# Performance work log

Hardware: AMD Instinct MI355X
Metric: run time of the kernel (lower is better)

Reference implementation:

```python
"""Hybrid bidirectional encoder block: parallel retention + short gated convolution branches.

One layer: h = RMSNorm(x). A single combined input projection of h yields the
columns for both mixers (retention q/k/v and SiLU gate; short-conv B, C, x and
SiLU gate) plus two per-channel merge-gate logits of width D_MODEL.
  Branch A: bidirectional multi-scale retention (RetNet) in chunkwise-recurrent
            form, rotary on q/k, learned per-head decay per direction, forward
            scan (inclusive of the diagonal) + backward scan (strict), summed,
            per-head RMS group norm, times SiLU gate.
  Branch B: y = B * conv3_centred(C * x_in), depthwise width-3, times SiLU gate.
Each branch is projected to D_MODEL, merged with sigmoid gates, then one output
projection; residual add. Final RMSNorm.
Input x: (BATCH, SEQ, D_MODEL) float32. Output: (BATCH, SEQ, D_MODEL).
"""
import jax, jax.numpy as jnp
from jax import lax
import numpy as np

D_MODEL = 2048
BATCH = 2
SEQ = 16384
DEPTH = 1

RET_HEADS = 8
RET_QK_DIM = 128
RET_V_DIM = 128
RET_QK_WIDTH = RET_HEADS * RET_QK_DIM
RET_WIDTH = RET_HEADS * RET_V_DIM
CONV_WIDTH = D_MODEL // 2
CONV_K = 3
CHUNK = 128
N_BRANCH = 2
ROPE_BASE = 10000.0
EPS = 1e-6
COL_SIZES = (RET_QK_WIDTH, RET_QK_WIDTH, RET_WIDTH, RET_WIDTH,
             CONV_WIDTH, CONV_WIDTH, CONV_WIDTH, CONV_WIDTH,
             N_BRANCH * D_MODEL)
COL_SPLITS = tuple(int(c) for c in np.cumsum(COL_SIZES)[:-1])
IN_COLS = int(sum(COL_SIZES))
BRANCH_WIDTH = RET_WIDTH


def rmsnorm(x, gain):
    xf = x.astype(jnp.float32)
    y = xf * lax.rsqrt(jnp.mean(xf * xf, axis=-1, keepdims=True) + EPS)
    return (y * gain.astype(jnp.float32)).astype(x.dtype)


def rotary(x):
    s, dh = x.shape[1], x.shape[-1]
    pos = jnp.arange(s, dtype=jnp.float32)
    inv_freq = ROPE_BASE ** (-jnp.arange(0, dh, 2, dtype=jnp.float32) / dh)
    ang = pos[:, None] * inv_freq[None, :]
    cos = jnp.cos(ang)[None, :, None, :]
    sin = jnp.sin(ang)[None, :, None, :]
    xf = x.astype(jnp.float32)
    x1, x2 = jnp.split(xf, 2, axis=-1)
    return jnp.concatenate([x1 * cos - x2 * sin, x2 * cos + x1 * sin], axis=-1)


def retention_dir(q, k, v, log_gamma, strict):
    """One-direction chunkwise retention: o_n = sum_{m<=n (or m<n)} gamma^(n-m) (q_n.k_m) v_m.
    q, k: (B, H, S, Dk); v: (B, H, S, Dv); log_gamma: (H,) float32."""
    b, h, s, dk = q.shape
    dv = v.shape[-1]
    n = s // CHUNK
    qc = q.reshape(b, h, n, CHUNK, dk)
    kc = k.reshape(b, h, n, CHUNK, dk)
    vc = v.reshape(b, h, n, CHUNK, dv)
    pos = jnp.arange(CHUNK, dtype=jnp.float32)
    diff = pos[:, None] - pos[None, :]
    mask = (diff > 0) if strict else (diff >= 0)
    lg = log_gamma[:, None, None]
    decay = jnp.where(mask[None], jnp.exp(jnp.where(mask, diff, 0.0)[None] * lg), 0.0)
    scores = jnp.einsum('bhncd,bhnld->bhncl', qc, kc) * decay[None, :, None]
    intra = jnp.einsum('bhncl,bhnle->bhnce', scores, vc)
    k_w = jnp.exp((CHUNK - pos)[None, :] * log_gamma[:, None])
    kv = jnp.einsum('bhncd,hc,bhnce->bhnde', kc, k_w, vc)
    chunk_decay = jnp.exp(CHUNK * log_gamma)[None, :, None, None]

    def step(state, kv_n):
        return chunk_decay * state + kv_n, state

    _, states = lax.scan(step, jnp.zeros((b, h, dk, dv), jnp.float32), jnp.moveaxis(kv, 2, 0))
    states = jnp.moveaxis(states, 0, 2)
    q_w = jnp.exp(pos[None, :] * log_gamma[:, None])
    cross = jnp.einsum('bhncd,hc,bhnde->bhnce', qc, q_w, states)
    return (intra + cross).reshape(b, h, s, dv)


def bidirectional_retention(q, k, v, logit_fwd, logit_bwd):
    lg_f = jax.nn.log_sigmoid(logit_fwd.astype(jnp.float32))
    lg_b = jax.nn.log_sigmoid(logit_bwd.astype(jnp.float32))
    fwd = retention_dir(q, k, v, lg_f, strict=False)
    flip = lambda t: jnp.flip(t, axis=2)
    bwd = flip(retention_dir(flip(q), flip(k), flip(v), lg_b, strict=True))
    return fwd + bwd


def short_conv_centred(u, w):
    rhs = w[:, None, :].astype(u.dtype)
    return lax.conv_general_dilated(
        u, rhs, window_strides=(1,), padding=[(CONV_K // 2, CONV_K // 2)],
        dimension_numbers=('NWC', 'WIO', 'NWC'), feature_group_count=u.shape[-1])


def setup_inputs(seed: int = 0) -> dict:
    key = jax.random.key(seed)
    ks = jax.random.split(key, 12)
    f32 = jnp.float32
    x = jax.random.normal(ks[0], (BATCH, SEQ, D_MODEL), f32)
    norm_gain = 1.0 + 0.02 * jax.random.normal(ks[1], (DEPTH, D_MODEL), f32)
    w_in = jax.random.normal(ks[2], (DEPTH, D_MODEL, IN_COLS), f32) * D_MODEL ** -0.5
    base_logit = jnp.log(2.0 ** (5.0 + jnp.arange(RET_HEADS, dtype=f32)) - 1.0)
    decay_logit_fwd = base_logit[None] + 0.1 * jax.random.normal(ks[3], (DEPTH, RET_HEADS), f32)
    decay_logit_bwd = base_logit[None] + 0.1 * jax.random.normal(ks[4], (DEPTH, RET_HEADS), f32)
    ret_gn_gain = 1.0 + 0.02 * jax.random.normal(ks[5], (DEPTH, RET_WIDTH), f32)
    conv_w = jax.random.normal(ks[6], (DEPTH, CONV_K, CONV_WIDTH), f32) * CONV_K ** -0.5
    w_branch = jax.random.normal(ks[7], (DEPTH, N_BRANCH, BRANCH_WIDTH, D_MODEL), f32) * BRANCH_WIDTH ** -0.5
    w_out = jax.random.normal(ks[8], (DEPTH, D_MODEL, D_MODEL), f32) * D_MODEL ** -0.5
    final_gain = 1.0 + 0.02 * jax.random.normal(ks[9], (D_MODEL,), f32)
    return {"x": x, "norm_gain": norm_gain, "w_in": w_in,
            "decay_logit_fwd": decay_logit_fwd, "decay_logit_bwd": decay_logit_bwd,
            "ret_gn_gain": ret_gn_gain, "conv_w": conv_w, "w_branch": w_branch,
            "w_out": w_out, "final_gain": final_gain}


def reference(x, norm_gain, w_in, decay_logit_fwd, decay_logit_bwd, ret_gn_gain,
              conv_w, w_branch, w_out, final_gain):
    b, s, _ = x.shape
    for layer in range(DEPTH):
        h = rmsnorm(x, norm_gain[layer])
        proj = jnp.einsum('bsd,df->bsf', h, w_in[layer])
        q, k, v, g_ret, c_b, c_c, c_x, g_conv, merge_logits = jnp.split(proj, COL_SPLITS, axis=-1)

        q = rotary(q.reshape(b, s, RET_HEADS, RET_QK_DIM))
        k = rotary(k.reshape(b, s, RET_HEADS, RET_QK_DIM)) * (RET_QK_DIM ** -0.5)
        v = v.reshape(b, s, RET_HEADS, RET_V_DIM).astype(jnp.float32)
        to_bhsd = lambda t: jnp.transpose(t, (0, 2, 1, 3))
        o = bidirectional_retention(to_bhsd(q), to_bhsd(k), to_bhsd(v),
                                    decay_logit_fwd[layer], decay_logit_bwd[layer])
        o = jnp.transpose(o, (0, 2, 1, 3))
        o = o * lax.rsqrt(jnp.mean(o * o, axis=-1, keepdims=True) + EPS)
        o = o.reshape(b, s, RET_WIDTH) * ret_gn_gain[layer].astype(jnp.float32)
        branch_ret = (o * jax.nn.silu(g_ret.astype(jnp.float32))).astype(x.dtype)

        conv = short_conv_centred(c_c * c_x, conv_w[layer])
        branch_conv = c_b * conv * jax.nn.silu(g_conv)

        branches = jnp.stack([branch_ret, branch_conv], axis=2)
        up = jnp.einsum('bsnf,nfd->bsnd', branches, w_branch[layer])
        gates = jax.nn.sigmoid(merge_logits.reshape(b, s, N_BRANCH, D_MODEL))
        merged = jnp.sum(gates * up, axis=2)
        out = jnp.einsum('bsd,de->bse', merged, w_out[layer])
        x = x + out.astype(x.dtype)
    return rmsnorm(x, final_gain)
```

## Files before the change

kernel.hip:

```cpp
#include <hip/hip_runtime.h>
#include <hip/hip_cooperative_groups.h>
#include <cstdio>
namespace cg = cooperative_groups;

#define LAS __attribute__((address_space(3)))
typedef unsigned short bf16_t;
typedef short bf16x8 __attribute__((ext_vector_type(8)));
typedef float f32x4 __attribute__((ext_vector_type(4)));
typedef unsigned u32x4 __attribute__((ext_vector_type(4)));
typedef unsigned u32x2 __attribute__((ext_vector_type(2)));

constexpr int T_TOK = 32768, DM = 2048, SEQ = 16384, NCOL = 12288;
constexpr size_t MiB = 1ull << 20;
constexpr size_t WS_H = 0, WS_KV = 0, WS_WIN = 128 * MiB, WS_WB = 176 * MiB, WS_WO = 184 * MiB, WS_COS = 192 * MiB, WS_SIN = 196 * MiB,
                 WS_Q = 200 * MiB, WS_K = 264 * MiB, WS_MERGED = 200 * MiB, WS_V = 328 * MiB, WS_SG = 392 * MiB, WS_UW = 456 * MiB, WS_ST = 456 * MiB,
                 WS_GATE = 584 * MiB, WS_BR = 840 * MiB, WS_SSQ = 968 * MiB, WS_END = 972 * MiB;
constexpr int LDS_BYTES = 147456;
constexpr int TS = 136;

struct Params {
    const float* x; const float* norm_gain; const float* w_in; const float* lg_f; const float* lg_b; const float* gn_gain;
    const float* conv_w; const float* w_branch; const float* w_out; const float* final_gain; float* out; unsigned char* ws;
};

typedef __bf16 bf16x2_t __attribute__((ext_vector_type(2)));
typedef float f32x2_t __attribute__((ext_vector_type(2)));
__device__ __forceinline__ unsigned cvt_pk_bf16(float lo, float hi) { f32x2_t v = {lo, hi}; bf16x2_t b = __builtin_convertvector(v, bf16x2_t); return __builtin_bit_cast(unsigned, b); }
__device__ __forceinline__ bf16_t f2bf(float f) { unsigned u = __float_as_uint(f); u += 0x7FFFu + ((u >> 16) & 1u); return (bf16_t)(u >> 16); }
__device__ __forceinline__ float bf_lo(unsigned w) { return __uint_as_float(w << 16); }
__device__ __forceinline__ float bf_hi(unsigned w) { return __uint_as_float(w & 0xffff0000u); }
__device__ __forceinline__ float sigmoidf_(float x) { return __builtin_amdgcn_rcpf(1.0f + __expf(-x)); }
__device__ __forceinline__ float log2_sigmoid(float x) { return -log1pf(expf(-x)) * 1.4426950408889634f; }

namespace pg8 {
constexpr int BM = 256, BK = 64, HALF = 128, HTB = HALF * BK * 2, STAGE_BYTES = 8 * HTB, NXCD = 8, WGM = 8;
__host__ __device__ __forceinline__ int lds_byte(int r, int c) { const int st = (r >> 4) * 2 + (c >> 5), rr = r & 15, cc = c & 31, ob = rr * 64 + cc * 2; return st * 1024 + (ob ^ (((ob >> 9) & 1) << 5)); }
__host__ __device__ __forceinline__ void stage_rc(int b, int& R, int& C) { const int st = b / 1024, sb = b % 1024, swz = sb ^ (((sb >> 9) & 1) << 5); R = (st >> 1) * 16 + swz / 64; C = (st & 1) * 32 + (swz % 64) / 2; }
__host__ __device__ __forceinline__ int perm32(int rho) { const int n = rho >> 4, i = rho & 15; return 8 * (i >> 2) + 4 * n + (i & 3); }

struct Unit { int pm, pn, z; };
struct Gemm { const bf16_t* A; const bf16_t* Bt; int M, N, K; size_t zA, zB; };

struct Order {
    int nM, nN, nwg, G, c, zsh;
    __device__ void init(int M, int N, int G_, int c_, int zsh_) { nM = M / BM; nN = N / BM; nwg = nM * nN; G = G_; c = c_; zsh = zsh_; }
    __device__ bool next(int i, Unit& u) const {
        const int ti = i >> zsh; u.z = i & ((1 << zsh) - 1);
        const long L = (long)ti * G + c; if (L >= nwg) return false;
        int wgid = (int)L; { const int q = nwg / NXCD, r = nwg % NXCD, xcd = wgid % NXCD, off = wgid / NXCD; wgid = (xcd < r ? xcd * (q + 1) : r * (q + 1) + (xcd - r) * q) + off; }
        const int nig = WGM * nN, gid = wgid / nig, fm = gid * WGM, gsz = (nM - fm) < WGM ? (nM - fm) : WGM;
        u.pm = fm + ((wgid % nig) % gsz); u.pn = (wgid % nig) / gsz; return true;
    }
};

template <class Epi>
__device__ __forceinline__ void gemm_phase(LAS unsigned char* lds, const Gemm g, const Order& S, const Epi& E) {
    const int tid = threadIdx.x, wid = __builtin_amdgcn_readfirstlane(tid >> 6), lane = tid & 63, wr = wid >> 2, wc = wid & 3, fr = lane & 15, fq = lane >> 4;
    const int K = g.K, nt = K / BK;
    unsigned voffA[2], voffB[2];
#pragma unroll
    for (int i = 0; i < 2; ++i) { int R, C; stage_rc(tid * 16 + i * 8192, R, C); const int Rb = Epi::PERM ? ((R & ~31) + perm32(R & 31)) : R;
        voffA[i] = (unsigned)(R * K + C) * 2u; voffB[i] = (unsigned)(Rb * K + C) * 2u; }
    const size_t kstep = (size_t)(BK * 2);
    const size_t hstep = (size_t)HALF * K * 2;
    const size_t tstep = 2 * hstep;
    const unsigned ldsw = (unsigned)wid * 1024u;
    const int aoff = lds_byte(wr * 64 + fr, fq * 8), boff = lds_byte(wc * 32 + fr, fq * 8);
#define PG8_SA(b, h) (((b) * 2 + (h)) * HTB)
#define PG8_SB(b, h) ((4 + (b) * 2 + (h)) * HTB)
#define PG8_STAGE(bufoff, gbase, voff) do { _Pragma("unroll") for (int _i = 0; _i < 2; ++_i) \
        __builtin_amdgcn_global_load_lds((const unsigned*)((const char*)(gbase) + (voff)[_i]), (LAS unsigned*)(lds + (bufoff) + ldsw + _i * 8192), 16, 0, 0); } while (0)
#define PG8_LDA(dst, b, h) do { _Pragma("unroll") for (int m = 0; m < 4; ++m) _Pragma("unroll") for (int k = 0; k < 2; ++k) dst[m][k] = *(const LAS bf16x8*)(lds + PG8_SA(b, h) + aoff + m * 2048 + k * 1024); } while (0)
#define PG8_LDB(dst, b, h) do { _Pragma("unroll") for (int n = 0; n < 2; ++n) _Pragma("unroll") for (int k = 0; k < 2; ++k) dst[n][k] = *(const LAS bf16x8*)(lds + PG8_SB(b, h) + boff + n * 2048 + k * 1024); } while (0)
#define PG8_MMA(ai, bj, At, Bt) do { __builtin_amdgcn_s_setprio(1); _Pragma("unroll") for (int m = 0; m < 4; ++m) _Pragma("unroll") for (int n = 0; n < 2; ++n) _Pragma("unroll") for (int k = 0; k < 2; ++k) \
        acc[ai][bj][m][n] = __builtin_amdgcn_mfma_f32_16x16x32_bf16(Bt[n][k], At[m][k], acc[ai][bj][m][n], 0, 0, 0); __builtin_amdgcn_s_setprio(0); } while (0)
#define PG8_WAIT_V(n) asm volatile("s_waitcnt vmcnt(" #n ")" ::: "memory")
#define PG8_WAIT_L(n) asm volatile("s_waitcnt lgkmcnt(" #n ")" ::: "memory")
#define PG8_BAR __builtin_amdgcn_s_barrier()
#define PG8_SCHED __builtin_amdgcn_sched_barrier(0)
    Unit cur, nxt; int ui = 0;
    if (!S.next(0, cur)) return;
    f32x4 acc[2][2][4][2];
#pragma unroll
    for (int a = 0; a < 2; ++a)
#pragma unroll
        for (int b = 0; b < 2; ++b)
#pragma unroll
            for (int m = 0; m < 4; ++m)
#pragma unroll
                for (int n = 0; n < 2; ++n) acc[a][b][m][n] = (f32x4){0.f, 0.f, 0.f, 0.f};
    bf16x8 At[4][2], B0[2][2], B1[2][2];
    const char* cA = (const char*)g.A + (size_t)cur.pm * tstep + (size_t)cur.z * g.zA; const char* cB = (const char*)g.Bt + (size_t)cur.pn * tstep + (size_t)cur.z * g.zB;
    PG8_STAGE(PG8_SB(0, 0), cB, voffB); PG8_STAGE(PG8_SA(0, 0), cA, voffA); PG8_STAGE(PG8_SB(0, 1), cB + hstep, voffB); PG8_STAGE(PG8_SA(0, 1), cA + hstep, voffA);
    if (wr == 1) PG8_BAR;
    PG8_WAIT_V(4); PG8_BAR;
    PG8_STAGE(PG8_SB(1, 0), cB + kstep, voffB); PG8_STAGE(PG8_SA(1, 0), cA + kstep, voffA); PG8_STAGE(PG8_SB(1, 1), cB + hstep + kstep, voffB);
    PG8_WAIT_V(6); PG8_BAR;
    for (;;) {
        const bool has_next = S.next(ui + 1, nxt);
// ... 117 lines not shown
                    const int row = row0 + ai * 128 + m * 16;
#pragma unroll
                    for (int bj = 0; bj < 2; ++bj) {
                        const f32x4 v0 = acc[ai][bj][m][0], v1 = acc[ai][bj][m][1];
                        u32x4 w; w.x = cvt_pk_bf16(sigmoidf_(v0[0]), sigmoidf_(v0[1])); w.y = cvt_pk_bf16(sigmoidf_(v0[2]), sigmoidf_(v0[3]));
                        w.z = cvt_pk_bf16(sigmoidf_(v1[0]), sigmoidf_(v1[1])); w.w = cvt_pk_bf16(sigmoidf_(v1[2]), sigmoidf_(v1[3]));
                        *(u32x4*)(base + (size_t)row * 4096 + bj * 128) = w; }
                }
        }
    }
};

struct Epi2 {
    static constexpr bool PERM = true;
    const bf16_t* GATE; bf16_t* MERGED;
    __device__ __forceinline__ void operator()(const f32x4 (&acc)[2][2][4][2], const pg8::Unit& u, int wr, int wc, int fr, int fq) const {
        const int row0 = u.pm * 256 + wr * 64 + fr, col = u.pn * 256 + wc * 32 + 8 * fq;
#pragma unroll
        for (int ai = 0; ai < 2; ++ai) {
            u32x4 gw[4][2], pw[4][2];
#pragma unroll
            for (int m = 0; m < 4; ++m)
#pragma unroll
                for (int bj = 0; bj < 2; ++bj) { const int row = row0 + ai * 128 + m * 16;
                    gw[m][bj] = *(const u32x4*)(GATE + (size_t)row * 4096 + u.z * 2048 + col + bj * 128);
                    pw[m][bj] = u.z ? *(const u32x4*)(MERGED + (size_t)row * 2048 + col + bj * 128) : (u32x4){0u, 0u, 0u, 0u}; }
#pragma unroll
            for (int m = 0; m < 4; ++m)
#pragma unroll
                for (int bj = 0; bj < 2; ++bj) { const int row = row0 + ai * 128 + m * 16;
                    const u32x4 g = gw[m][bj], pv = pw[m][bj]; const f32x4 v0 = acc[ai][bj][m][0], v1 = acc[ai][bj][m][1];
                    u32x4 w;
                    w.x = cvt_pk_bf16(bf_lo(g.x) * v0[0] + bf_lo(pv.x), bf_hi(g.x) * v0[1] + bf_hi(pv.x));
                    w.y = cvt_pk_bf16(bf_lo(g.y) * v0[2] + bf_lo(pv.y), bf_hi(g.y) * v0[3] + bf_hi(pv.y));
                    w.z = cvt_pk_bf16(bf_lo(g.z) * v1[0] + bf_lo(pv.z), bf_hi(g.z) * v1[1] + bf_hi(pv.z));
                    w.w = cvt_pk_bf16(bf_lo(g.w) * v1[2] + bf_lo(pv.w), bf_hi(g.w) * v1[3] + bf_hi(pv.w));
                    *(u32x4*)(MERGED + (size_t)row * 2048 + col + bj * 128) = w; }
        }
    }
};

struct Epi3 {
    static constexpr bool PERM = false;
    const float* X; float* OUT; float* SSQ;
    __device__ __forceinline__ void operator()(const f32x4 (&acc)[2][2][4][2], const pg8::Unit& u, int wr, int wc, int fr, int fq) const {
        const int row0 = u.pm * 256 + wr * 64 + fr, col0 = u.pn * 256 + wc * 32 + 4 * fq;
#pragma unroll
        for (int ai = 0; ai < 2; ++ai) {
            f32x4 xv[4][2][2];
#pragma unroll
            for (int m = 0; m < 4; ++m)
#pragma unroll
                for (int bj = 0; bj < 2; ++bj)
#pragma unroll
                    for (int n = 0; n < 2; ++n) xv[m][bj][n] = *(const f32x4*)(X + (size_t)(row0 + ai * 128 + m * 16) * 2048 + col0 + bj * 128 + n * 16);
#pragma unroll
            for (int m = 0; m < 4; ++m) {
                const int row = row0 + ai * 128 + m * 16; const size_t off = (size_t)row * 2048 + col0; float ss = 0.f;
#pragma unroll
                for (int bj = 0; bj < 2; ++bj)
#pragma unroll
                    for (int n = 0; n < 2; ++n) { const f32x4 y = xv[m][bj][n] + acc[ai][bj][m][n];
                        *(f32x4*)(OUT + off + bj * 128 + n * 16) = y; ss += (y[0] * y[0] + y[1] * y[1]) + (y[2] * y[2] + y[3] * y[3]); }
                ss += __shfl_xor(ss, 16); ss += __shfl_xor(ss, 32);
                if (fq == 0) SSQ[(size_t)row * 32 + u.pn * 4 + wc] = ss;
            }
        }
    }
};

__device__ __forceinline__ int win_src_col(int c, float& scale) {
    scale = 1.0f;
    if (c < 2048) { const int p = c & 127; if (c >= 1024) scale = 0.08838834764831845f; return (c & ~127) + (p >> 1) + 64 * (p & 1); }
    if (c < 4096 || c >= 8192) return c;
    const int l = (c - 4096) & 255, ct = (c - 4096) >> 8, bj = l >> 7, rem = l & 127, wc = rem >> 5, fq = (rem & 31) >> 3, j8 = rem & 7;
    const int ch = 64 * ct + 16 * wc + 4 * fq + (j8 & 3);
    const int qty = bj == 0 ? (j8 < 4 ? 1 : 2) : (j8 < 4 ? 0 : 3);
    return 4096 + qty * 1024 + ch;
}

__device__ void phase_prologue(const Params& p, LAS unsigned char* lds) {
    const int tid = threadIdx.x, G = gridDim.x;
    unsigned char* ws = p.ws;
    LAS float* tile = (LAS float*)lds;
    for (int tix = blockIdx.x; tix < 8192; tix += G) {
        const float* src; bf16_t* dst; int ld, Kd, n0, k0; bool isin = false;
        if (tix < 6144) { src = p.w_in; dst = (bf16_t*)(ws + WS_WIN); ld = NCOL; Kd = 2048; n0 = (tix >> 5) * 64; k0 = (tix & 31) * 64; isin = true; }
        else if (tix < 7168) { const int t = tix - 6144, z = t >> 9, tt = t & 511; src = p.w_branch + (size_t)z * 1024 * 2048; dst = (bf16_t*)(ws + WS_WB) + (size_t)z * 2048 * 1024; ld = 2048; Kd = 1024; n0 = (tt >> 4) * 64; k0 = (tt & 15) * 64; }
        else { const int t = tix - 7168; src = p.w_out; dst = (bf16_t*)(ws + WS_WO); ld = 2048; Kd = 2048; n0 = (t >> 5) * 64; k0 = (t & 31) * 64; }
        __syncthreads();
        { const int nn = tid & 63, kk0 = tid >> 6; float sc = 1.0f; const int scol = isin ? win_src_col(n0 + nn, sc) : (n0 + nn);
#pragma unroll
          for (int it = 0; it < 8; ++it) { const int kk = kk0 + 8 * it; tile[kk * 65 + nn] = src[(size_t)(k0 + kk) * ld + scol] * sc; } }
        __syncthreads();
        { const int nn = tid >> 3, kq = tid & 7; float v[8];
#pragma unroll
          for (int j = 0; j < 8; ++j) v[j] = tile[(kq * 8 + j) * 65 + nn];
          u32x4 w; w.x = cvt_pk_bf16(v[0], v[1]); w.y = cvt_pk_bf16(v[2], v[3]); w.z = cvt_pk_bf16(v[4], v[5]); w.w = cvt_pk_bf16(v[6], v[7]);
          *(u32x4*)(dst + (size_t)(n0 + nn) * Kd + k0 + kq * 8) = w; }
    }
    {
        float* COS = (float*)(ws + WS_COS); float* SIN = (float*)(ws + WS_SIN);
        for (int idx = blockIdx.x * 512 + tid; idx < SEQ * 64; idx += G * 512) {
            const int pos = idx >> 6, i = idx & 63;
            const float invf = (float)exp2(-(double)i * (13.287712379549449 / 64.0));
            const float angf = (float)pos * invf;
            const double a = (double)angf;
            const double n = rint(a * 0.15915494309189535);
            double r = fma(-n, 6.283185307179586, a); r = fma(-n, 2.4492935982947064e-16, r);
            const double qd = rint(r * 0.6366197723675814); const int q = (int)qd;
            double y = fma(-qd, 1.5707963267948966, r); y = fma(-qd, 6.123233995736766e-17, y);
            const double y2 = y * y;
            double sp = -2.5052108385441720e-08; sp = fma(sp, y2, 2.7557319223985893e-06); sp = fma(sp, y2, -1.9841269841269841e-04); sp = fma(sp, y2, 8.3333333333333332e-03); sp = fma(sp, y2, -1.6666666666666666e-01);
            const double sy = fma(y * y2, sp, y);
            double cp = 2.0876756987868099e-09; cp = fma(cp, y2, -2.7557319223985888e-07); cp = fma(cp, y2, 2.4801587301587302e-05); cp = fma(cp, y2, -1.3888888888888889e-03); cp = fma(cp, y2, 4.1666666666666664e-02); cp = fma(cp, y2, -0.5);
            const double cy = fma(y2, cp, 1.0);
            double s, c;
            switch (q & 3) { case 0: s = sy; c = cy; break; case 1: s = cy; c = -sy; break; case 2: s = -sy; c = -cy; break; default: s = -cy; c = sy; break; }
            COS[idx] = (float)c; SIN[idx] = (float)s;
        }
    }
    {
        bf16_t* H = (bf16_t*)(ws + WS_H); const int lane = tid & 63, wv = tid >> 6;
        f32x4 gn[8];
#pragma unroll
        for (int i = 0; i < 8; ++i) gn[i] = *(const f32x4*)(p.norm_gain + i * 256 + lane * 4);
        for (int row = (blockIdx.x * 8 + wv) * 2; row < T_TOK; row += G * 16) {
            f32x4 v[2][8]; float ss[2] = {0.f, 0.f};
#pragma unroll
            for (int r = 0; r < 2; ++r)
#pragma unroll
                for (int i = 0; i < 8; ++i) v[r][i] = *(const f32x4*)(p.x + (size_t)(row + r) * DM + i * 256 + lane * 4);
#pragma unroll
            for (int r = 0; r < 2; ++r) {
#pragma unroll
                for (int i = 0; i < 8; ++i) ss[r] += (v[r][i][0] * v[r][i][0] + v[r][i][1] * v[r][i][1]) + (v[r][i][2] * v[r][i][2] + v[r][i][3] * v[r][i][3]);
#pragma unroll
                for (int o = 32; o >= 1; o >>= 1) ss[r] += __shfl_xor(ss[r], o);
                const float rstd = rsqrtf(ss[r] * (1.0f / 2048.0f) + 1e-6f);
#pragma unroll
                for (int i = 0; i < 8; ++i) {
                    u32x2 w; w.x = cvt_pk_bf16(v[r][i][0] * rstd * gn[i][0], v[r][i][1] * rstd * gn[i][1]); w.y = cvt_pk_bf16(v[r][i][2] * rstd * gn[i][2], v[r][i][3] * rstd * gn[i][3]);
                    *(u32x2*)(H + (size_t)(row + r) * DM + i * 256 + lane * 4) = w; }
            }
        }
    }
}

__device__ __forceinline__ void mm128(f32x4 (&acc)[4][2], const LAS bf16_t* At, const LAS bf16_t* Bt, int wr, int wc, int fr, int fq) {
    __builtin_amdgcn_sched_barrier(0);
#pragma unroll 1
    for (int kb = 0; kb < 4; ++kb) {
        bf16x8 a[4], b[2];
#pragma unroll
        for (int m = 0; m < 4; ++m) a[m] = *(const LAS bf16x8*)(At + (64 * wr + 16 * m + fr) * TS + kb * 32 + fq * 8);
#pragma unroll
        for (int n = 0; n < 2; ++n) b[n] = *(const LAS bf16x8*)(Bt + (32 * wc + 16 * n + fr) * TS + kb * 32 + fq * 8);
#pragma unroll
        for (int m = 0; m < 4; ++m)
#pragma unroll
            for (int n = 0; n < 2; ++n) acc[m][n] = __builtin_amdgcn_mfma_f32_16x16x32_bf16(b[n], a[m], acc[m][n], 0, 0, 0);
    }
}
__device__ __forceinline__ void zero_acc(f32x4 (&acc)[4][2]) {
#pragma unroll
    for (int m = 0; m < 4; ++m)
#pragma unroll
        for (int n = 0; n < 2; ++n) acc[m][n] = (f32x4){0.f, 0.f, 0.f, 0.f};
}
__device__ __forceinline__ void stage_nat(LAS bf16_t* dst, const bf16_t* src, size_t ld, int tid) {
#pragma unroll
    for (int it = 0; it < 4; ++it) { const int idx = tid + 512 * it, row = idx >> 4, cg8 = idx & 15;
        const u32x4 v = *(const u32x4*)(src + (size_t)row * ld + cg8 * 8); *(LAS u32x4*)(dst + row * TS + cg8 * 8) = v; }
}

__device__ void phase_r1(const Params& p, LAS unsigned char* lds) {
    const int tid = threadIdx.x, wid = __builtin_amdgcn_readfirstlane(tid >> 6), lane = tid & 63, wr = wid >> 2, wc = wid & 3, fr = lane & 15, fq = lane >> 4;
    LAS bf16_t* VT = (LAS bf16_t*)lds; LAS bf16_t* KfT = VT + 128 * TS; LAS bf16_t* KbT = KfT + 128 * TS;
    const bf16_t* Kg = (const bf16_t*)(p.ws + WS_K); const bf16_t* Vg = (const bf16_t*)(p.ws + WS_V); bf16_t* KV = (bf16_t*)(p.ws + WS_KV);
    for (int unit = blockIdx.x; unit < 2048; unit += gridDim.x) {
        const int bh = unit >> 7, n = unit & 127, b = bh >> 3, h = bh & 7;
        const float lgf = log2_sigmoid(p.lg_f[h]), lgb = log2_sigmoid(p.lg_b[h]);
        const size_t rowbase = (size_t)b * SEQ + (size_t)n * 128;
        __syncthreads();
        { const int s = tid & 127, eg0 = tid >> 7;
          const float wf = exp2f((float)(128 - s) * lgf), wb = exp2f((float)(s + 1) * lgb);
#pragma unroll
          for (int it = 0; it < 4; ++it) { const int eg = eg0 + 4 * it;
              const u32x4 kw = *(const u32x4*)(Kg + (rowbase + s) * 1024 + h * 128 + eg * 8);
              const u32x4 vw = *(const u32x4*)(Vg + (rowbase + s) * 1024 + h * 128 + eg * 8);
              const unsigned kk[4] = {kw.x, kw.y, kw.z, kw.w}, vv[4] = {vw.x, vw.y, vw.z, vw.w};
#pragma unroll
              for (int j = 0; j < 4; ++j) { const float k0 = bf_lo(kk[j]), k1 = bf_hi(kk[j]); const int r0 = (eg * 8 + 2 * j) * TS + s, r1 = r0 + TS;
                  KfT[r0] = f2bf(k0 * wf); KfT[r1] = f2bf(k1 * wf); KbT[r0] = f2bf(k0 * wb); KbT[r1] = f2bf(k1 * wb);
                  VT[r0] = (bf16_t)(vv[j] & 0xffffu); VT[r1] = (bf16_t)(vv[j] >> 16); } } }
        __syncthreads();
#pragma unroll
        for (int dir = 0; dir < 2; ++dir) {
            f32x4 acc[4][2]; zero_acc(acc);
            mm128(acc, VT, dir ? KbT : KfT, wr, wc, fr, fq);
            bf16_t* dst = KV + ((size_t)((dir * 16 + bh) * 128 + n)) * 16384;
#pragma unroll
            for (int m = 0; m < 4; ++m)
#pragma unroll
                for (int nn = 0; nn < 2; ++nn) { const int e = 64 * wr + 16 * m + fr, d = 32 * wc + 16 * nn + 4 * fq;
                    u32x2 w; w.x = cvt_pk_bf16(acc[m][nn][0], acc[m][nn][1]); w.y = cvt_pk_bf16(acc[m][nn][2], acc[m][nn][3]);
                    *(u32x2*)(dst + e * 128 + d) = w; }
        }
    }
}

__device__ void phase_conv(const Params& p) {
    const int tid = threadIdx.x; const int cg4 = tid & 255, half = tid >> 8;
    const unsigned* UW = (const unsigned*)(p.ws + WS_UW); bf16_t* BR1 = (bf16_t*)(p.ws + WS_BR) + (size_t)T_TOK * 1024;
    const f32x4 k0 = *(const f32x4*)(p.conv_w + cg4 * 4), k1 = *(const f32x4*)(p.conv_w + 1024 + cg4 * 4), k2 = *(const f32x4*)(p.conv_w + 2048 + cg4 * 4);
    for (int unit = blockIdx.x; unit < 512; unit += gridDim.x) {
        const int tb = unit * 64 + half * 32;
        for (int bt = 0; bt < 4; ++bt) {
            const int t0 = tb + bt * 8;
            u32x4 r[10];
#pragma unroll
            for (int j = 0; j < 10; ++j) {
                const bool valid = !((j == 0 && (t0 & (SEQ - 1)) == 0) || (j == 9 && ((t0 + 8) & (SEQ - 1)) == 0));
                r[j] = valid ? *(const u32x4*)(UW + (size_t)(t0 - 1 + j) * 1024 + cg4 * 4) : (u32x4){0u, 0u, 0u, 0u}; }
#pragma unroll
            for (int i = 0; i < 8; ++i) {
                const u32x4 prev = r[i], cur = r[i + 1], nxt = r[i + 2];
                const float c0 = k0[0] * bf_lo(prev.x) + k1[0] * bf_lo(cur.x) + k2[0] * bf_lo(nxt.x);
                const float c1 = k0[1] * bf_lo(prev.y) + k1[1] * bf_lo(cur.y) + k2[1] * bf_lo(nxt.y);
                const float c2 = k0[2] * bf_lo(prev.z) + k1[2] * bf_lo(cur.z) + k2[2] * bf_lo(nxt.z);
                const float c3 = k0[3] * bf_lo(prev.w) + k1[3] * bf_lo(cur.w) + k2[3] * bf_lo(nxt.w);
                u32x2 w; w.x = cvt_pk_bf16(c0 * bf_hi(cur.x), c1 * bf_hi(cur.y)); w.y = cvt_pk_bf16(c2 * bf_hi(cur.z), c3 * bf_hi(cur.w));
                *(u32x2*)(BR1 + (size_t)(t0 + i) * 1024 + cg4 * 4) = w;
            }
        }
    }
}

__device__ void phase_scan(const Params& p) {
    const int tid = threadIdx.x;
    const bf16_t* KV = (const bf16_t*)(p.ws + WS_KV); bf16_t* ST = (bf16_t*)(p.ws + WS_ST);
    for (int item = blockIdx.x * 512 + tid; item < 131072; item += gridDim.x * 512) {
        const int q = item & 4095, bh = (item >> 12) & 15, dir = item >> 16, h = bh & 7;
        const float lg = dir ? log2_sigmoid(p.lg_b[h]) : log2_sigmoid(p.lg_f[h]);
        const float a = exp2f(128.0f * lg);
        const size_t base = (size_t)((dir * 16 + bh) * 128) * 16384 + (size_t)q * 4;
        float s0 = 0.f, s1 = 0.f, s2 = 0.f, s3 = 0.f;
        for (int step = 0; step < 128; step += 8) {
            u32x2 kv[8];
#pragma unroll
            for (int j = 0; j < 8; ++j) { const int n = dir ? 127 - (step + j) : (step + j); kv[j] = *(const u32x2*)(KV + base + (size_t)n * 16384); }
#pragma unroll
            for (int j = 0; j < 8; ++j) { const int n = dir ? 127 - (step + j) : (step + j);
                u32x2 w; w.x = cvt_pk_bf16(s0, s1); w.y = cvt_pk_bf16(s2, s3); *(u32x2*)(ST + base + (size_t)n * 16384) = w;
                s0 = a * s0 + bf_lo(kv[j].x); s1 = a * s1 + bf_hi(kv[j].x); s2 = a * s2 + bf_lo(kv[j].y); s3 = a * s3 + bf_hi(kv[j].y); }
        }
    }
}

__device__ void phase_r3(const Params& p, LAS unsigned char* lds) {
    const int tid = threadIdx.x, wid = __builtin_amdgcn_readfirstlane(tid >> 6), lane = tid & 63, wr = wid >> 2, wc = wid & 3, fr = lane & 15, fq = lane >> 4;
    LAS bf16_t* Qs = (LAS bf16_t*)lds; LAS bf16_t* Ks = Qs + 128 * TS; LAS bf16_t* VT = Ks + 128 * TS; LAS bf16_t* Ss = VT + 128 * TS; LAS float* red = (LAS float*)(Ss + 128 * TS);
    const bf16_t* Qg = (const bf16_t*)(p.ws + WS_Q); const bf16_t* Kg = (const bf16_t*)(p.ws + WS_K); const bf16_t* Vg = (const bf16_t*)(p.ws + WS_V);
    const bf16_t* SG = (const bf16_t*)(p.ws + WS_SG); const bf16_t* ST = (const bf16_t*)(p.ws + WS_ST); bf16_t* BR0 = (bf16_t*)(p.ws + WS_BR);
    for (int unit = blockIdx.x; unit < 2048; unit += gridDim.x) {
        const int bh = unit >> 7, n = unit & 127, b = bh >> 3, h = bh & 7;
        const float lgf = log2_sigmoid(p.lg_f[h]), lgb = log2_sigmoid(p.lg_b[h]);
        const size_t rowbase = (size_t)b * SEQ + (size_t)n * 128;
        const bf16_t* Sf = ST + ((size_t)((0 * 16 + bh) * 128 + n)) * 16384; const bf16_t* Sb = ST + ((size_t)((1 * 16 + bh) * 128 + n)) * 16384;
        __syncthreads();
        stage_nat(Qs, Qg + rowbase * 1024 + h * 128, 1024, tid);
        stage_nat(Ks, Kg + rowbase * 1024 + h * 128, 1024, tid);
        stage_nat(Ss, Sf, 128, tid);
        { const int s = tid & 127, eg0 = tid >> 7;
#pragma unroll
          for (int it = 0; it < 4; ++it) { const int eg = eg0 + 4 * it;
              const u32x4 vw = *(const u32x4*)(Vg + (rowbase + s) * 1024 + h * 128 + eg * 8); const unsigned vv[4] = {vw.x, vw.y, vw.z, vw.w};
#pragma unroll
              for (int j = 0; j < 4; ++j) { const int r0 = (eg * 8 + 2 * j) * TS + s; VT[r0] = (bf16_t)(vv[j] & 0xffffu); VT[r0 + TS] = (bf16_t)(vv[j] >> 16); } } }
        __syncthreads();
        f32x4 accP[4][2], acc1[4][2], acc2[4][2];
        zero_acc(accP); mm128(accP, Qs, Ks, wr, wc, fr, fq);
#pragma unroll
        for (int m = 0; m < 4; ++m)
#pragma unroll
            for (int nn = 0; nn < 2; ++nn)
#pragma unroll
                for (int j = 0; j < 4; ++j) { const int t = 64 * wr + 16 * m + fr, s = 32 * wc + 16 * nn + 4 * fq + j; const int df = t - s;
                    accP[m][nn][j] *= (df >= 0) ? exp2f((float)df * lgf) : exp2f((float)(-df) * lgb); }
        zero_acc(acc1); mm128(acc1, Qs, Ss, wr, wc, fr, fq);
#pragma unroll
        for (int m = 0; m < 4; ++m) { const float sc = exp2f((float)(64 * wr + 16 * m + fr) * lgf);
#pragma unroll
            for (int nn = 0; nn < 2; ++nn) acc1[m][nn] *= sc; }
        __syncthreads();
#pragma unroll
        for (int m = 0; m < 4; ++m)
#pragma unroll
            for (int nn = 0; nn < 2; ++nn) { const int t = 64 * wr + 16 * m + fr, s = 32 * wc + 16 * nn + 4 * fq;
                u32x2 w; w.x = cvt_pk_bf16(accP[m][nn][0], accP[m][nn][1]); w.y = cvt_pk_bf16(accP[m][nn][2], accP[m][nn][3]);
                *(LAS u32x2*)(Ks + t * TS + s) = w; }
        stage_nat(Ss, Sb, 128, tid);
        __syncthreads();
        zero_acc(acc2); mm128(acc2, Qs, Ss, wr, wc, fr, fq);
#pragma unroll
        for (int m = 0; m < 4; ++m) { const float sc = exp2f((float)(127 - (64 * wr + 16 * m + fr)) * lgb);
#pragma unroll
            for (int nn = 0; nn < 2; ++nn) acc1[m][nn] += acc2[m][nn] * sc; }
        mm128(acc1, Ks, VT, wr, wc, fr, fq);
#pragma unroll
        for (int m = 0; m < 4; ++m) { float ss = 0.f;
#pragma unroll
            for (int nn = 0; nn < 2; ++nn) ss += (acc1[m][nn][0] * acc1[m][nn][0] + acc1[m][nn][1] * acc1[m][nn][1]) + (acc1[m][nn][2] * acc1[m][nn][2] + acc1[m][nn][3] * acc1[m][nn][3]);
            ss += __shfl_xor(ss, 16); ss += __shfl_xor(ss, 32);
            if (fq == 0) red[(64 * wr + 16 * m + fr) * 4 + wc] = ss; }
        __syncthreads();
#pragma unroll
        for (int m = 0; m < 4; ++m) { const int t = 64 * wr + 16 * m + fr; const f32x4 r4 = *(const LAS f32x4*)(red + t * 4);
            const float rstd = rsqrtf(((r4[0] + r4[1]) + (r4[2] + r4[3])) * (1.0f / 128.0f) + 1e-6f);
#pragma unroll
            for (int nn = 0; nn < 2; ++nn) { const int e0 = 32 * wc + 16 * nn + 4 * fq; const f32x4 gg = *(const f32x4*)(p.gn_gain + h * 128 + e0);
                const u32x2 sg = *(const u32x2*)(SG + (rowbase + t) * 1024 + h * 128 + e0);
                u32x2 w; w.x = cvt_pk_bf16(acc1[m][nn][0] * rstd * gg[0] * bf_lo(sg.x), acc1[m][nn][1] * rstd * gg[1] * bf_hi(sg.x));
                w.y = cvt_pk_bf16(acc1[m][nn][2] * rstd * gg[2] * bf_lo(sg.y), acc1[m][nn][3] * rstd * gg[3] * bf_hi(sg.y));
                *(u32x2*)(BR0 + (rowbase + t) * 1024 + h * 128 + e0) = w; } }
    }
}

__device__ void phase_final(const Params& p) {
    const int tid = threadIdx.x, lane = tid & 63, wv = tid >> 6; const float* SSQ = (const float*)(p.ws + WS_SSQ);
    f32x4 g[8];
#pragma unroll
    for (int i = 0; i < 8; ++i) g[i] = *(const f32x4*)(p.final_gain + i * 256 + lane * 4);
    for (int row = (blockIdx.x * 8 + wv) * 2; row < T_TOK; row += gridDim.x * 16) {
        float ss[2]; f32x4 y[2][8];
#pragma unroll
        for (int r = 0; r < 2; ++r) { ss[r] = lane < 32 ? SSQ[(size_t)(row + r) * 32 + lane] : 0.f;
#pragma unroll
            for (int i = 0; i < 8; ++i) y[r][i] = *(const f32x4*)(p.out + (size_t)(row + r) * DM + i * 256 + lane * 4); }
#pragma unroll
        for (int r = 0; r < 2; ++r) {
#pragma unroll
            for (int o = 32; o >= 1; o >>= 1) ss[r] += __shfl_xor(ss[r], o);
            const float rstd = rsqrtf(ss[r] * (1.0f / 2048.0f) + 1e-6f);
#pragma unroll
            for (int i = 0; i < 8; ++i) *(f32x4*)(p.out + (size_t)(row + r) * DM + i * 256 + lane * 4) = y[r][i] * rstd * g[i]; }
    }
}

__device__ __forceinline__ void grid_barrier(cg::grid_group& grid) {
    asm volatile("s_waitcnt vmcnt(0) lgkmcnt(0)" ::: "memory");
    grid.sync();
    __builtin_amdgcn_fence(__ATOMIC_ACQUIRE, "agent");
    asm volatile("s_waitcnt vmcnt(0)" ::: "memory");
}

__global__ void __launch_bounds__(512, 2) fwd_megakernel(Params p) {
    extern __shared__ __attribute__((aligned(16))) unsigned char lds_raw[];
    LAS unsigned char* lds = (LAS unsigned char*)lds_raw;
    cg::grid_group grid = cg::this_grid();
    unsigned char* ws = p.ws;
    const int G = gridDim.x, c = blockIdx.x;

#ifndef PHM
#define PHM 255
#endif
    if (PHM & 1) phase_prologue(p, lds);
    grid_barrier(grid);
    if (PHM & 2) {
        pg8::Gemm g{(const bf16_t*)(ws + WS_H), (const bf16_t*)(ws + WS_WIN), T_TOK, NCOL, 2048, 0, 0};
        pg8::Order S; S.init(T_TOK, NCOL, G, c, 0);
        Epi1 E{(bf16_t*)(ws + WS_Q), (bf16_t*)(ws + WS_K), (bf16_t*)(ws + WS_V), (bf16_t*)(ws + WS_SG), (bf16_t*)(ws + WS_UW), (bf16_t*)(ws + WS_GATE), (const float*)(ws + WS_COS), (const float*)(ws + WS_SIN)};
        pg8::gemm_phase<Epi1>(lds, g, S, E);
    }
    grid_barrier(grid);
    if (PHM & 4) phase_r1(p, lds);
    if (PHM & 4) phase_conv(p);
    grid_barrier(grid);
    if (PHM & 8) phase_scan(p);
    grid_barrier(grid);
    if (PHM & 16) phase_r3(p, lds);
    grid_barrier(grid);
    if (PHM & 32) {
        pg8::Gemm g{(const bf16_t*)(ws + WS_BR), (const bf16_t*)(ws + WS_WB), T_TOK, 2048, 1024, (size_t)T_TOK * 1024 * 2, (size_t)2048 * 1024 * 2};
        pg8::Order S; S.init(T_TOK, 2048, G, c, 1);
        Epi2 E{(const bf16_t*)(ws + WS_GATE), (bf16_t*)(ws + WS_MERGED)};
        pg8::gemm_phase<Epi2>(lds, g, S, E);
    }
    grid_barrier(grid);
    if (PHM & 64) {
        pg8::Gemm g{(const bf16_t*)(ws + WS_MERGED), (const bf16_t*)(ws + WS_WO), T_TOK, 2048, 2048, 0, 0};
        pg8::Order S; S.init(T_TOK, 2048, G, c, 0);
        Epi3 E{p.x, p.out, (float*)(ws + WS_SSQ)};
        pg8::gemm_phase<Epi3>(lds, g, S, E);
    }
    grid_barrier(grid);
    if (PHM & 128) phase_final(p);
}

extern "C" void kernel_launch(void* const* d_in, const int* in_sizes, int n_in, void* d_out, int out_size, void* d_ws, size_t ws_size, hipStream_t stream) {
    static int grid_blocks = 0;
    if (!grid_blocks) {
        if (n_in != 10 || out_size != T_TOK * DM || ws_size < WS_END) { fprintf(stderr, "kernel_launch: unexpected shapes (n_in %d out %d ws %zu)\n", n_in, out_size, ws_size); grid_blocks = -1; return; }
        int dev = 0, cus = 0, per_cu = 0;
        hipGetDevice(&dev);
        hipDeviceGetAttribute(&cus, hipDeviceAttributeMultiprocessorCount, dev);
        if (hipFuncSetAttribute((const void*)fwd_megakernel, hipFuncAttributeMaxDynamicSharedMemorySize, LDS_BYTES) != hipSuccess) { fprintf(stderr, "kernel_launch: hipFuncSetAttribute failed\n"); grid_blocks = -1; return; }
// ... 14 lines not shown
```

Measured before the change: 2.781 ms.

## Prefetch next unit's Q/K into registers and factor decay exponentials in retention phase

The retention output phase now loads the next work unit's Q and K tiles into registers while the current unit computes, and issues V, state and gate loads into registers before the barrier before writing them to LDS. The per-element decay exp2 in the intra-chunk mask is factored into per-row and per-column exponentials, and fast exp2/rsq intrinsics replace the library calls. Decay log-sigmoids are computed once in the prologue and stored in the workspace. The register prefetch raises register pressure and could reduce occupancy, and the factored decay form may lose precision for large exponents.

```diff
diff --git a/kernel.hip b/kernel.hip
--- a/kernel.hip
+++ b/kernel.hip
@@ -14,7 +14,7 @@
 constexpr size_t MiB = 1ull << 20;
 constexpr size_t WS_H = 0, WS_KV = 0, WS_WIN = 128 * MiB, WS_WB = 176 * MiB, WS_WO = 184 * MiB, WS_COS = 192 * MiB, WS_SIN = 196 * MiB,
                  WS_Q = 200 * MiB, WS_K = 264 * MiB, WS_MERGED = 200 * MiB, WS_V = 328 * MiB, WS_SG = 392 * MiB, WS_UW = 456 * MiB, WS_ST = 456 * MiB,
-                 WS_GATE = 584 * MiB, WS_BR = 840 * MiB, WS_SSQ = 968 * MiB, WS_END = 972 * MiB;
+                 WS_GATE = 584 * MiB, WS_BR = 840 * MiB, WS_SSQ = 968 * MiB, WS_LG = 972 * MiB, WS_END = 973 * MiB;
 constexpr int LDS_BYTES = 147456;
 constexpr int TS = 136;
 
@@ -298,6 +298,7 @@
 __device__ void phase_prologue(const Params& p, LAS unsigned char* lds) {
     const int tid = threadIdx.x, G = gridDim.x;
     unsigned char* ws = p.ws;
+    if (blockIdx.x == 0 && tid < 16) ((float*)(ws + WS_LG))[tid] = log2_sigmoid(tid < 8 ? p.lg_f[tid] : p.lg_b[tid - 8]);
     LAS float* tile = (LAS float*)lds;
     for (int tix = blockIdx.x; tix < 8192; tix += G) {
         const float* src; bf16_t* dst; int ld, Kd, n0, k0; bool isin = false;
@@ -396,7 +397,7 @@
     const bf16_t* Kg = (const bf16_t*)(p.ws + WS_K); const bf16_t* Vg = (const bf16_t*)(p.ws + WS_V); bf16_t* KV = (bf16_t*)(p.ws + WS_KV);
     for (int unit = blockIdx.x; unit < 2048; unit += gridDim.x) {
         const int bh = unit >> 7, n = unit & 127, b = bh >> 3, h = bh & 7;
-        const float lgf = log2_sigmoid(p.lg_f[h]), lgb = log2_sigmoid(p.lg_b[h]);
+        const float lgf = ((const float*)(p.ws + WS_LG))[h], lgb = ((const float*)(p.ws + WS_LG))[8 + h];
         const size_t rowbase = (size_t)b * SEQ + (size_t)n * 128;
         __syncthreads();
         { const int s = tid & 127, eg0 = tid >> 7;
@@ -458,7 +459,7 @@
     const bf16_t* KV = (const bf16_t*)(p.ws + WS_KV); bf16_t* ST = (bf16_t*)(p.ws + WS_ST);
     for (int item = blockIdx.x * 512 + tid; item < 131072; item += gridDim.x * 512) {
         const int q = item & 4095, bh = (item >> 12) & 15, dir = item >> 16, h = bh & 7;
-        const float lg = dir ? log2_sigmoid(p.lg_b[h]) : log2_sigmoid(p.lg_f[h]);
+        const float lg = ((const float*)(p.ws + WS_LG))[dir * 8 + h];
         const float a = exp2f(128.0f * lg);
         const size_t base = (size_t)((dir * 16 + bh) * 128) * 16384 + (size_t)q * 4;
         float s0 = 0.f, s1 = 0.f, s2 = 0.f, s3 = 0.f;
@@ -474,41 +475,75 @@
     }
 }
 
+__device__ __forceinline__ void ld_nat(u32x4 (&r)[4], const bf16_t* src, size_t ld, int tid) {
+#pragma unroll
+    for (int it = 0; it < 4; ++it) { const int idx = tid + 512 * it, row = idx >> 4, cg8 = idx & 15; r[it] = *(const u32x4*)(src + (size_t)row * ld + cg8 * 8); }
+}
+__device__ __forceinline__ void st_nat(LAS bf16_t* dst, const u32x4 (&r)[4], int tid) {
+#pragma unroll
+    for (int it = 0; it < 4; ++it) { const int idx = tid + 512 * it, row = idx >> 4, cg8 = idx & 15; *(LAS u32x4*)(dst + row * TS + cg8 * 8) = r[it]; }
+}
+__device__ __forceinline__ void ld_tr(u32x4 (&r)[4], const bf16_t* src, int tid) {
+    const int s = tid & 127, eg0 = tid >> 7;
+#pragma unroll
+    for (int it = 0; it < 4; ++it) r[it] = *(const u32x4*)(src + (size_t)s * 1024 + (eg0 + 4 * it) * 8);
+}
+__device__ __forceinline__ void st_tr(LAS bf16_t* dst, const u32x4 (&r)[4], int tid) {
+    const int s = tid & 127, eg0 = tid >> 7;
+#pragma unroll
+    for (int it = 0; it < 4; ++it) { const int eg = eg0 + 4 * it; const unsigned vv[4] = {r[it].x, r[it].y, r[it].z, r[it].w};
+#pragma unroll
+        for (int j = 0; j < 4; ++j) { const int r0 = (eg * 8 + 2 * j) * TS + s; dst[r0] = (bf16_t)(vv[j] & 0xffffu); dst[r0 + TS] = (bf16_t)(vv[j] >> 16); } }
+}
+
 __device__ void phase_r3(const Params& p, LAS unsigned char* lds) {
     const int tid = threadIdx.x, wid = __builtin_amdgcn_readfirstlane(tid >> 6), lane = tid & 63, wr = wid >> 2, wc = wid & 3, fr = lane & 15, fq = lane >> 4;
     LAS bf16_t* Qs = (LAS bf16_t*)lds; LAS bf16_t* Ks = Qs + 128 * TS; LAS bf16_t* VT = Ks + 128 * TS; LAS bf16_t* Ss = VT + 128 * TS; LAS float* red = (LAS float*)(Ss + 128 * TS);
     const bf16_t* Qg = (const bf16_t*)(p.ws + WS_Q); const bf16_t* Kg = (const bf16_t*)(p.ws + WS_K); const bf16_t* Vg = (const bf16_t*)(p.ws + WS_V);
     const bf16_t* SG = (const bf16_t*)(p.ws + WS_SG); const bf16_t* ST = (const bf16_t*)(p.ws + WS_ST); bf16_t* BR0 = (bf16_t*)(p.ws + WS_BR);
-    for (int unit = blockIdx.x; unit < 2048; unit += gridDim.x) {
+    const int G = gridDim.x;
+    u32x4 rq[4], rk[4];
+    { const int unit = blockIdx.x;
+      if (unit < 2048) { const int bh = unit >> 7, n = unit & 127, b = bh >> 3, h = bh & 7; const size_t rowbase = (size_t)b * SEQ + (size_t)n * 128;
+        ld_nat(rq, Qg + rowbase * 1024 + h * 128, 1024, tid); ld_nat(rk, Kg + rowbase * 1024 + h * 128, 1024, tid); } }
+    for (int unit = blockIdx.x; unit < 2048; unit += G) {
         const int bh = unit >> 7, n = unit & 127, b = bh >> 3, h = bh & 7;
-        const float lgf = log2_sigmoid(p.lg_f[h]), lgb = log2_sigmoid(p.lg_b[h]);
+        const float lgf = ((const float*)(p.ws + WS_LG))[h], lgb = ((const float*)(p.ws + WS_LG))[8 + h];
         const size_t rowbase = (size_t)b * SEQ + (size_t)n * 128;
-        const bf16_t* Sf = ST + ((size_t)((0 * 16 + bh) * 128 + n)) * 16384; const bf16_t* Sb = ST + ((size_t)((1 * 16 + bh) * 128 + n)) * 16384;
-        __syncthreads();
-        stage_nat(Qs, Qg + rowbase * 1024 + h * 128, 1024, tid);
-        stage_nat(Ks, Kg + rowbase * 1024 + h * 128, 1024, tid);
-        stage_nat(Ss, Sf, 128, tid);
-        { const int s = tid & 127, eg0 = tid >> 7;
-#pragma unroll
-          for (int it = 0; it < 4; ++it) { const int eg = eg0 + 4 * it;
-              const u32x4 vw = *(const u32x4*)(Vg + (rowbase + s) * 1024 + h * 128 + eg * 8); const unsigned vv[4] = {vw.x, vw.y, vw.z, vw.w};
-#pragma unroll
-              for (int j = 0; j < 4; ++j) { const int r0 = (eg * 8 + 2 * j) * TS + s; VT[r0] = (bf16_t)(vv[j] & 0xffffu); VT[r0 + TS] = (bf16_t)(vv[j] >> 16); } } }
+        u32x4 rv[4], rs[4], rb[4];
+        ld_tr(rv, Vg + rowbase * 1024 + h * 128, tid); ld_nat(rs, ST + ((size_t)((0 * 16 + bh) * 128 + n)) * 16384, 128, tid);
+        ld_nat(rb, ST + ((size_t)((1 * 16 + bh) * 128 + n)) * 16384, 128, tid);
+        u32x2 sg[4][2];
+#pragma unroll
+        for (int nn = 0; nn < 2; ++nn) { const int e0 = 32 * wc + 16 * nn + 4 * fq;
+#pragma unroll
+            for (int m = 0; m < 4; ++m) sg[m][nn] = *(const u32x2*)(SG + (rowbase + 64 * wr + 16 * m + fr) * 1024 + h * 128 + e0); }
+        __builtin_amdgcn_sched_barrier(0);
+        __syncthreads();
+        st_nat(Qs, rq, tid); st_nat(Ks, rk, tid); st_nat(Ss, rs, tid); st_tr(VT, rv, tid);
+        __builtin_amdgcn_sched_barrier(0);
         __syncthreads();
         f32x4 accP[4][2], acc1[4][2], acc2[4][2];
         zero_acc(accP); mm128(accP, Qs, Ks, wr, wc, fr, fq);
+        float rowf[4], rowb[4], colf[2][4], colb[2][4];
+#pragma unroll
+        for (int m = 0; m < 4; ++m) { const float tf = (float)(64 * wr + 16 * m + fr); rowf[m] = __builtin_amdgcn_exp2f(tf * lgf); rowb[m] = __builtin_amdgcn_exp2f(-tf * lgb); }
+#pragma unroll
+        for (int nn = 0; nn < 2; ++nn)
+#pragma unroll
+            for (int j = 0; j < 4; ++j) { const float sf = (float)(32 * wc + 16 * nn + 4 * fq + j); colf[nn][j] = __builtin_amdgcn_exp2f(-sf * lgf); colb[nn][j] = __builtin_amdgcn_exp2f(sf * lgb); }
 #pragma unroll
         for (int m = 0; m < 4; ++m)
 #pragma unroll
             for (int nn = 0; nn < 2; ++nn)
 #pragma unroll
-                for (int j = 0; j < 4; ++j) { const int t = 64 * wr + 16 * m + fr, s = 32 * wc + 16 * nn + 4 * fq + j; const int df = t - s;
-                    accP[m][nn][j] *= (df >= 0) ? exp2f((float)df * lgf) : exp2f((float)(-df) * lgb); }
+                for (int j = 0; j < 4; ++j) { const int t = 64 * wr + 16 * m + fr, s = 32 * wc + 16 * nn + 4 * fq + j;
+                    accP[m][nn][j] *= (s <= t) ? rowf[m] * colf[nn][j] : rowb[m] * colb[nn][j]; }
         zero_acc(acc1); mm128(acc1, Qs, Ss, wr, wc, fr, fq);
 #pragma unroll
-        for (int m = 0; m < 4; ++m) { const float sc = exp2f((float)(64 * wr + 16 * m + fr) * lgf);
-#pragma unroll
-            for (int nn = 0; nn < 2; ++nn) acc1[m][nn] *= sc; }
+        for (int m = 0; m < 4; ++m)
+#pragma unroll
+            for (int nn = 0; nn < 2; ++nn) acc1[m][nn] *= rowf[m];
         __syncthreads();
 #pragma unroll
         for (int m = 0; m < 4; ++m)
@@ -516,13 +551,19 @@
             for (int nn = 0; nn < 2; ++nn) { const int t = 64 * wr + 16 * m + fr, s = 32 * wc + 16 * nn + 4 * fq;
                 u32x2 w; w.x = cvt_pk_bf16(accP[m][nn][0], accP[m][nn][1]); w.y = cvt_pk_bf16(accP[m][nn][2], accP[m][nn][3]);
                 *(LAS u32x2*)(Ks + t * TS + s) = w; }
-        stage_nat(Ss, Sb, 128, tid);
+        st_nat(Ss, rb, tid);
+        __builtin_amdgcn_sched_barrier(0);
+        { const int nu = unit + G;
+          if (nu < 2048) { const int bh2 = nu >> 7, n2 = nu & 127, b2 = bh2 >> 3, h2 = bh2 & 7; const size_t rowbase2 = (size_t)b2 * SEQ + (size_t)n2 * 128;
+            ld_nat(rq, Qg + rowbase2 * 1024 + h2 * 128, 1024, tid); ld_nat(rk, Kg + rowbase2 * 1024 + h2 * 128, 1024, tid); } }
+        __builtin_amdgcn_sched_barrier(0);
         __syncthreads();
         zero_acc(acc2); mm128(acc2, Qs, Ss, wr, wc, fr, fq);
-#pragma unroll
-        for (int m = 0; m < 4; ++m) { const float sc = exp2f((float)(127 - (64 * wr + 16 * m + fr)) * lgb);
-#pragma unroll
-            for (int nn = 0; nn < 2; ++nn) acc1[m][nn] += acc2[m][nn] * sc; }
+        { const float g127 = __builtin_amdgcn_exp2f(127.0f * lgb);
+#pragma unroll
+          for (int m = 0; m < 4; ++m) { const float sc = g127 * rowb[m];
+#pragma unroll
+            for (int nn = 0; nn < 2; ++nn) acc1[m][nn] += acc2[m][nn] * sc; } }
         mm128(acc1, Ks, VT, wr, wc, fr, fq);
 #pragma unroll
         for (int m = 0; m < 4; ++m) { float ss = 0.f;
@@ -533,12 +574,11 @@
         __syncthreads();
 #pragma unroll
         for (int m = 0; m < 4; ++m) { const int t = 64 * wr + 16 * m + fr; const f32x4 r4 = *(const LAS f32x4*)(red + t * 4);
-            const float rstd = rsqrtf(((r4[0] + r4[1]) + (r4[2] + r4[3])) * (1.0f / 128.0f) + 1e-6f);
+            const float rstd = __builtin_amdgcn_rsqf(((r4[0] + r4[1]) + (r4[2] + r4[3])) * (1.0f / 128.0f) + 1e-6f);
 #pragma unroll
             for (int nn = 0; nn < 2; ++nn) { const int e0 = 32 * wc + 16 * nn + 4 * fq; const f32x4 gg = *(const f32x4*)(p.gn_gain + h * 128 + e0);
-                const u32x2 sg = *(const u32x2*)(SG + (rowbase + t) * 1024 + h * 128 + e0);
-                u32x2 w; w.x = cvt_pk_bf16(acc1[m][nn][0] * rstd * gg[0] * bf_lo(sg.x), acc1[m][nn][1] * rstd * gg[1] * bf_hi(sg.x));
-                w.y = cvt_pk_bf16(acc1[m][nn][2] * rstd * gg[2] * bf_lo(sg.y), acc1[m][nn][3] * rstd * gg[3] * bf_hi(sg.y));
+                u32x2 w; w.x = cvt_pk_bf16(acc1[m][nn][0] * rstd * gg[0] * bf_lo(sg[m][nn].x), acc1[m][nn][1] * rstd * gg[1] * bf_hi(sg[m][nn].x));
+                w.y = cvt_pk_bf16(acc1[m][nn][2] * rstd * gg[2] * bf_lo(sg[m][nn].y), acc1[m][nn][3] * rstd * gg[3] * bf_hi(sg[m][nn].y));
                 *(u32x2*)(BR0 + (rowbase + t) * 1024 + h * 128 + e0) = w; } }
     }
 }
```

After: 2.704 ms. 1.03x faster.
